# Optimization experiments

Measured on AMD Instinct MI355X. Metric: run time of the kernel, lower is better.

The kernel has to match this reference:

```python
"""Hybrid bidirectional encoder block with parallel head groups (Hymba-style).

One layer:
  h  = RMSNorm(x)
  z  = h @ W_in                       -> [q | k | v | u] column partition
  ya = 2-D neighbourhood attention(q, k, v)   (16 heads x 64, QK-norm, 2-D rel-pos bias)
  ys = bidirectional S5 (u)           (64 channel groups x 16, 64-dim complex state per group) + GELU + GLU
  x  = x + concat(RMSNorm(ya), RMSNorm(ys)) @ W_out
  x  = x + SwiGLU(RMSNorm(x))

Inputs: x [BATCH, SEQ, D_MODEL] float32 plus per-layer parameters stacked on a leading DEPTH axis.
Output: [BATCH, SEQ, D_MODEL].
"""
import math
import jax, jax.numpy as jnp
from jax import lax

D_MODEL = 2048
BATCH = 4
SEQ = 4096
DEPTH = 1

GRID_W = 64
WIN_H = 8
WIN_W = 16
ATTN_WIDTH = D_MODEL // 2
SSM_WIDTH = D_MODEL - ATTN_WIDTH
MIX_WIDTH = ATTN_WIDTH + SSM_WIDTH
HEAD_DIM = 64
N_HEADS = ATTN_WIDTH // HEAD_DIM
SSM_GROUP_CH = 16
SSM_GROUPS = SSM_WIDTH // SSM_GROUP_CH
SSM_STATE = 64
N_DIRS = 2
D_FF = ((8 * D_MODEL + 3 * 256 - 1) // (3 * 256)) * 256
IN_WIDTH = 3 * ATTN_WIDTH + SSM_WIDTH
RMS_EPS = 1e-6
NEG_INF = -1e30


def rmsnorm(x, g):
    xf = x.astype(jnp.float32)
    y = xf * lax.rsqrt(jnp.mean(xf * xf, axis=-1, keepdims=True) + RMS_EPS)
    return (y * g.astype(jnp.float32)).astype(x.dtype)


def neighbourhood_attention(q, k, v, q_gain, k_gain, rpb):
    """q,k,v: [B, S, H, Dh]; rpb: [H, 2*WIN_H-1, 2*WIN_W-1]. Returns [B, S, H*Dh]."""
    b, s, h, dh = q.shape
    rows = s // GRID_W
    kh = min(WIN_H, rows)
    q = rmsnorm(q, q_gain)
    k = rmsnorm(k, k_gain)
    qg = q.reshape(b, rows, GRID_W, h, dh)
    kg = k.reshape(b, rows, GRID_W, h, dh)
    vg = v.reshape(b, rows, GRID_W, h, dh)
    r_idx = jnp.arange(rows)
    row_start = jnp.clip(r_idx - kh // 2, 0, rows - kh)
    key_rows = row_start[:, None] + jnp.arange(kh)[None, :]
    k_blk = kg[:, key_rows]
    v_blk = vg[:, key_rows]
    c_idx = jnp.arange(GRID_W)
    col_start = jnp.clip(c_idx - WIN_W // 2, 0, GRID_W - WIN_W)
    col_in = (c_idx[None, :] >= col_start[:, None]) & (c_idx[None, :] < col_start[:, None] + WIN_W)
    dr_idx = key_rows - r_idx[:, None] + (WIN_H - 1)
    dc_idx = jnp.clip(c_idx[None, :] - c_idx[:, None], -(WIN_W - 1), WIN_W - 1) + (WIN_W - 1)
    bias = rpb[:, dr_idx[:, None, :, None], dc_idx[None, :, None, :]].astype(jnp.float32)
    scale = 1.0 / math.sqrt(dh)
    scores = jnp.einsum('brqhd,brikhd->bhrqik', qg, k_blk).astype(jnp.float32) * scale
    scores = jnp.where(col_in[None, None, None, :, None, :], scores + bias[None], NEG_INF)
    p = jax.nn.softmax(scores.reshape(b, h, rows, GRID_W, kh * GRID_W), axis=-1)
    p = p.reshape(b, h, rows, GRID_W, kh, GRID_W).astype(v.dtype)
    out = jnp.einsum('bhrqik,brikhd->brqhd', p, v_blk)
    return out.reshape(b, s, h * dh)


def _linear_recurrence(e1, e2):
    a1, b1 = e1
    a2, b2 = e2
    return a2 * a1, a2 * b1 + b2


def s5_bidirectional(u, a_re, a_im, b_re, b_im, c_re, c_im, log_step, d_skip, w_glu, b_glu):
    """u: [B, S, SSM_WIDTH]. a_*: [2, G, P]; b_*: [2, G, P, C]; c_*: [2, G, C, P];
    log_step: [2, G]; d_skip: [SSM_WIDTH]; w_glu: [SSM_WIDTH, SSM_WIDTH]; b_glu: [SSM_WIDTH]."""
    b, s, _ = u.shape
    ug = u.astype(jnp.float32).reshape(b, s, SSM_GROUPS, SSM_GROUP_CH)
    uc = lax.complex(ug, jnp.zeros_like(ug))
    y = jnp.zeros_like(ug)
    for d in range(N_DIRS):
        lam = lax.complex(jnp.minimum(a_re[d].astype(jnp.float32), -1e-4), a_im[d].astype(jnp.float32))
        dt = jnp.exp(log_step[d].astype(jnp.float32))[:, None]
        lam_bar = jnp.exp(lam * dt)
        b_mat = lax.complex(b_re[d].astype(jnp.float32), b_im[d].astype(jnp.float32))
        b_bar = ((lam_bar - 1.0) / lam)[:, :, None] * b_mat
        c_mat = lax.complex(c_re[d].astype(jnp.float32), c_im[d].astype(jnp.float32))
        bu = jnp.einsum('bsgc,gpc->bsgp', uc, b_bar)
        a_seq = jnp.broadcast_to(lam_bar[None, None], (1, s, SSM_GROUPS, SSM_STATE))
        _, states = lax.associative_scan(_linear_recurrence, (a_seq, bu), reverse=(d == 1), axis=1)
        y = y + jnp.real(jnp.einsum('bsgp,gcp->bsgc', states, c_mat))
    y = y.reshape(b, s, SSM_WIDTH) + d_skip.astype(jnp.float32) * ug.reshape(b, s, SSM_WIDTH)
    y = jax.nn.gelu(y.astype(u.dtype))
    return y * jax.nn.sigmoid(y @ w_glu + b_glu)


def setup_inputs(seed: int = 0) -> dict:
    key = jax.random.key(seed)
    ks = jax.random.split(key, 24)
    f32 = jnp.float32
    L, G, P, C = DEPTH, SSM_GROUPS, SSM_STATE, SSM_GROUP_CH
    nrm = lambda k, shp, sc: jax.random.normal(k, shp, f32) * sc
    a_im_base = jnp.pi * jnp.arange(P, dtype=f32)
    return {
        "x": jax.random.normal(ks[0], (BATCH, SEQ, D_MODEL), f32),
        "g_mix": 1.0 + nrm(ks[1], (L, D_MODEL), 0.05),
        "w_in": nrm(ks[2], (L, D_MODEL, IN_WIDTH), D_MODEL ** -0.5),
        "q_gain": 1.0 + nrm(ks[3], (L, HEAD_DIM), 0.05),
        "k_gain": 1.0 + nrm(ks[4], (L, HEAD_DIM), 0.05),
        "rpb": nrm(ks[5], (L, N_HEADS, 2 * WIN_H - 1, 2 * WIN_W - 1), 0.5),
        "ssm_a_re": -0.5 + nrm(ks[6], (L, N_DIRS, G, P), 0.01),
        "ssm_a_im": a_im_base + nrm(ks[7], (L, N_DIRS, G, P), 0.01),
        "ssm_b_re": nrm(ks[8], (L, N_DIRS, G, P, C), (2 * C) ** -0.5),
        "ssm_b_im": nrm(ks[9], (L, N_DIRS, G, P, C), (2 * C) ** -0.5),
        "ssm_c_re": nrm(ks[10], (L, N_DIRS, G, C, P), (2 * P) ** -0.5),
        "ssm_c_im": nrm(ks[11], (L, N_DIRS, G, C, P), (2 * P) ** -0.5),
        "ssm_log_step": jax.random.uniform(ks[12], (L, N_DIRS, G), f32, math.log(1e-3), math.log(1e-1)),
        "ssm_d": nrm(ks[13], (L, SSM_WIDTH), 1.0),
        "w_glu": nrm(ks[14], (L, SSM_WIDTH, SSM_WIDTH), SSM_WIDTH ** -0.5),
        "b_glu": nrm(ks[15], (L, SSM_WIDTH), 0.02),
        "g_out_attn": 1.0 + nrm(ks[16], (L, ATTN_WIDTH), 0.05),
        "g_out_ssm": 1.0 + nrm(ks[17], (L, SSM_WIDTH), 0.05),
        "w_out": nrm(ks[18], (L, MIX_WIDTH, D_MODEL), MIX_WIDTH ** -0.5),
        "g_ffn": 1.0 + nrm(ks[19], (L, D_MODEL), 0.05),
        "w_ffn_gate": nrm(ks[20], (L, D_MODEL, D_FF), D_MODEL ** -0.5),
        "w_ffn_up": nrm(ks[21], (L, D_MODEL, D_FF), D_MODEL ** -0.5),
        "w_ffn_down": nrm(ks[22], (L, D_FF, D_MODEL), D_FF ** -0.5),
    }


def reference(x, g_mix, w_in, q_gain, k_gain, rpb, ssm_a_re, ssm_a_im, ssm_b_re, ssm_b_im,
              ssm_c_re, ssm_c_im, ssm_log_step, ssm_d, w_glu, b_glu, g_out_attn, g_out_ssm,
              w_out, g_ffn, w_ffn_gate, w_ffn_up, w_ffn_down):
    b, s, _ = x.shape
    for l in range(DEPTH):
        h = rmsnorm(x, g_mix[l])
        z = h @ w_in[l]
        q, k, v, u = jnp.split(z, [ATTN_WIDTH, 2 * ATTN_WIDTH, 3 * ATTN_WIDTH], axis=-1)
        q = q.reshape(b, s, N_HEADS, HEAD_DIM)
        k = k.reshape(b, s, N_HEADS, HEAD_DIM)
        v = v.reshape(b, s, N_HEADS, HEAD_DIM)
        ya = neighbourhood_attention(q, k, v, q_gain[l], k_gain[l], rpb[l])
        ys = s5_bidirectional(u, ssm_a_re[l], ssm_a_im[l], ssm_b_re[l], ssm_b_im[l],
                              ssm_c_re[l], ssm_c_im[l], ssm_log_step[l], ssm_d[l],
                              w_glu[l], b_glu[l])
        y = jnp.concatenate([rmsnorm(ya, g_out_attn[l]), rmsnorm(ys, g_out_ssm[l])], axis=-1)
        x = x + y @ w_out[l]
        h = rmsnorm(x, g_ffn[l])
        x = x + (jax.nn.silu(h @ w_ffn_gate[l]) * (h @ w_ffn_up[l])) @ w_ffn_down[l]
    return x
```

## Files before the change

### kernel.hip

```cpp
#include <hip/hip_runtime.h>
#include <cstdio>
#include <cstdint>

#define DUP_PHASE (-1)
#ifndef MK_N_LAUNCHES
#define MK_N_LAUNCHES 1
#endif

#define GAS __attribute__((address_space(1)))
#define LAS __attribute__((address_space(3)))
typedef unsigned short bf16_t;
typedef short bf16x8 __attribute__((ext_vector_type(8)));
typedef short s16x4 __attribute__((ext_vector_type(4)));
typedef float f32x4 __attribute__((ext_vector_type(4)));
typedef float f32x2 __attribute__((ext_vector_type(2)));
typedef unsigned u32x4 __attribute__((ext_vector_type(4)));
typedef unsigned u32x2 __attribute__((ext_vector_type(2)));

constexpr int BATCH = 4, SEQ = 4096, DM = 2048, M = BATCH * SEQ;
constexpr int AW = 1024, SW = 1024, NH = 16, HD = 64, NQKV = 3 * AW, INW = 4096, DFF = 5632;
constexpr int GRIDW = 64, NROWS = SEQ / GRIDW;
constexpr int SG = 64, SC = 16, SP = 64;
constexpr int CL = 32, NCH = SEQ / CL, RCH = M / CL;
constexpr int KS5 = CL * SC + 256;
// ... 94 lines not shown
    if (!S.next(0, cur)) return;
    f32x4 acc[2][2][4][2];
#pragma unroll
    for (int a = 0; a < 2; ++a)
#pragma unroll
        for (int b = 0; b < 2; ++b)
#pragma unroll
            for (int m = 0; m < 4; ++m)
#pragma unroll
                for (int n = 0; n < 2; ++n) acc[a][b][m][n] = (f32x4){0.f, 0.f, 0.f, 0.f};
    bf16x8 At[4][2], B0[2][2], B1[2][2];
    const char* cA = (const char*)g.A + ((size_t)cur.g * g.sA + (size_t)cur.pm * BM * g.lda + (size_t)cur.kh * K) * 2;
    const char* cB = (const char*)g.Bt + ((size_t)cur.g * g.sB + (size_t)cur.pn * BM * g.ldb + (size_t)cur.kh * K) * 2;
    PG8_STAGE(PG8_SB(0, 0), cB, voffB); PG8_STAGE(PG8_SB(0, 1), cB + hstepB, voffB); PG8_STAGE(PG8_SA(0, 0), cA, voffA); PG8_STAGE(PG8_SA(0, 1), cA + hstepA, voffA);
    if (wr == 1) PG8_BAR;
    PG8_WAIT_V(2); PG8_BAR;
    PG8_STAGE(PG8_SB(1, 0), cB + kstep, voffB); PG8_STAGE(PG8_SA(1, 0), cA + kstep, voffA); PG8_STAGE(PG8_SB(1, 1), cB + hstepB + kstep, voffB);
    PG8_WAIT_V(6); PG8_BAR;
    for (;;) {
        const bool has_next = S.next(ui + 1, nxt);
        const char* nA = has_next ? (const char*)g.A + ((size_t)nxt.g * g.sA + (size_t)nxt.pm * BM * g.lda + (size_t)nxt.kh * K) * 2 : cA;
        const char* nB = has_next ? (const char*)g.Bt + ((size_t)nxt.g * g.sB + (size_t)nxt.pn * BM * g.ldb + (size_t)nxt.kh * K) * 2 : cB;
        for (int t = 0; t < nt; t += 2) {
            const bool last = (t == nt - 2);
            const char* a1 = cA + (size_t)(t + 1) * kstep;
            const char* a2 = last ? nA : cA + (size_t)(t + 2) * kstep; const char* b2 = last ? nB : cB + (size_t)(t + 2) * kstep;
            const char* a3 = a2 + kstep; const char* b3 = b2 + kstep;
            PG8_LDB(B0, 0, 0); PG8_LDB(B1, 0, 1); PG8_SCHED; PG8_LDA(At, 0, 0); PG8_STAGE(PG8_SA(1, 1), a1 + hstepA, voffA);
            PG8_WAIT_V(8); PG8_WAIT_L(0); PG8_BAR; PG8_MMA(0, 0, At, B0); PG8_MMA(0, 1, At, B1); PG8_BAR; PG8_SCHED;
            PG8_LDA(At, 0, 1); PG8_STAGE(PG8_SB(0, 0), b2, voffB); PG8_STAGE(PG8_SB(0, 1), b2 + hstepB, voffB); PG8_STAGE(PG8_SA(0, 0), a2, voffA);
            PG8_WAIT_V(8); PG8_WAIT_L(0); PG8_BAR; PG8_MMA(1, 0, At, B0); PG8_MMA(1, 1, At, B1); PG8_BAR; PG8_SCHED;
            PG8_LDB(B0, 1, 0); PG8_LDB(B1, 1, 1); PG8_SCHED; PG8_LDA(At, 1, 0); PG8_STAGE(PG8_SA(0, 1), a2 + hstepA, voffA);
            PG8_WAIT_V(8); PG8_WAIT_L(0); PG8_BAR; PG8_MMA(0, 0, At, B0); PG8_MMA(0, 1, At, B1); PG8_BAR; PG8_SCHED;
            PG8_LDA(At, 1, 1); PG8_STAGE(PG8_SB(1, 0), b3, voffB); PG8_STAGE(PG8_SB(1, 1), b3 + hstepB, voffB); PG8_STAGE(PG8_SA(1, 0), a3, voffA);
            PG8_WAIT_V(8); PG8_WAIT_L(0); PG8_BAR; PG8_MMA(1, 0, At, B0); PG8_MMA(1, 1, At, B1); PG8_BAR; PG8_SCHED;
        }
        if (wr == 0) PG8_BAR;
        E(acc, cur, wr, wc, fr, fq);
        if (!has_next) break;
        if (!(Epi::KSPLIT && cur.kh == 0)) {
#pragma unroll
        for (int a = 0; a < 2; ++a)
#pragma unroll
            for (int b = 0; b < 2; ++b)
#pragma unroll
                for (int m = 0; m < 4; ++m)
#pragma unroll
                    for (int n = 0; n < 2; ++n) acc[a][b][m][n] = (f32x4){0.f, 0.f, 0.f, 0.f};
        }
        cur = nxt; cA = nA; cB = nB; ++ui;
        if (wr == 1) PG8_BAR;
    }
    PG8_WAIT_V(0);
    PG8_BAR;
#undef PG8_SA
#undef PG8_SB
#undef PG8_STAGE
#undef PG8_LDA
#undef PG8_LDB
#undef PG8_MMA
#undef PG8_WAIT_V
#undef PG8_WAIT_L
#undef PG8_BAR
#undef PG8_SCHED
}

__device__ __forceinline__ u32x4 pack8(const f32x4 a, const f32x4 b) { u32x4 w; w.x = cvt_pk_bf16(a[0], a[1]); w.y = cvt_pk_bf16(a[2], a[3]); w.z = cvt_pk_bf16(b[0], b[1]); w.w = cvt_pk_bf16(b[2], b[3]); return w; }

struct EpiZ {
    static constexpr bool PERM = true, KSPLIT = false;
    bf16_t* QKV; bf16_t* A5; const float* qg; const float* kg; LAS float* X;
    __device__ __forceinline__ void operator()(f32x4 (&acc)[2][2][4][2], const Unit& u, int wr, int wc, int fr, int fq) const {
        if (u.pn < 8) {
#pragma unroll
            for (int ai = 0; ai < 2; ++ai)
#pragma unroll
                for (int m = 0; m < 4; ++m)
#pragma unroll
                    for (int bj = 0; bj < 2; ++bj) { const f32x4 a0 = acc[ai][bj][m][0], a1 = acc[ai][bj][m][1];
                        float ss = (a0[0] * a0[0] + a0[1] * a0[1]) + (a0[2] * a0[2] + a0[3] * a0[3]) + (a1[0] * a1[0] + a1[1] * a1[1]) + (a1[2] * a1[2] + a1[3] * a1[3]);
                        ss += __shfl_xor(ss, 16); ss += __shfl_xor(ss, 32);
                        if (fq == 0) X[(ai * HALF + wr * 64 + m * 16 + fr) * 8 + bj * 4 + wc] = ss; }
            asm volatile("s_waitcnt lgkmcnt(0)" ::: "memory"); __builtin_amdgcn_s_barrier(); asm volatile("" ::: "memory");
            const float* gp = (u.pn < 4 ? qg : kg) + ((wc & 1) * 32 + 8 * fq); const float gs = u.pn < 4 ? 0.125f : 1.0f;
            const f32x4 g0 = *(const f32x4*)gp * gs, g1 = *(const f32x4*)(gp + 4) * gs;
#pragma unroll
            for (int ai = 0; ai < 2; ++ai)
#pragma unroll
                for (int m = 0; m < 4; ++m) { const int rl = ai * HALF + wr * 64 + m * 16 + fr, row = u.pm * BM + rl;
#pragma unroll
                    for (int bj = 0; bj < 2; ++bj) { const f32x2 pr = *(const LAS f32x2*)(X + rl * 8 + bj * 4 + (wc & 2)); const float rn = __builtin_amdgcn_rsqf((pr.x + pr.y) * (1.0f / HD) + RMS_EPS);
                        const int c8 = u.pn * BM + bj * HALF + wc * 32 + 8 * fq;
                        *(u32x4*)(QKV + (size_t)row * NQKV + c8) = pack8(acc[ai][bj][m][0] * g0 * rn, acc[ai][bj][m][1] * g1 * rn); } }
            return;
        }
#pragma unroll
        for (int ai = 0; ai < 2; ++ai)
#pragma unroll
            for (int m = 0; m < 4; ++m) { const int row = u.pm * BM + ai * HALF + wr * 64 + m * 16 + fr;
#pragma unroll
                for (int bj = 0; bj < 2; ++bj) { const int c8 = u.pn * BM + bj * HALF + wc * 32 + 8 * fq; const u32x4 w = pack8(acc[ai][bj][m][0], acc[ai][bj][m][1]);
                    if (u.pn < 12) *(u32x4*)(QKV + (size_t)row * NQKV + c8) = w;
                    else { const int ch = c8 - NQKV, gg = ch >> 4, c0 = ch & 15, R = row >> 5, s = row & 31; *(u32x4*)(A5 + ((size_t)gg * RCH + R) * KS5 + s * SC + c0) = w; } } }
    }
};
struct EpiE {
    static constexpr bool PERM = false, KSPLIT = false;
    float* E;
    __device__ __forceinline__ void operator()(f32x4 (&acc)[2][2][4][2], const Unit& u, int wr, int wc, int fr, int fq) const {
#pragma unroll
        for (int ai = 0; ai < 2; ++ai)
#pragma unroll
            for (int m = 0; m < 4; ++m) { const int R = u.pm * BM + ai * HALF + wr * 64 + m * 16 + fr; float* rowp = E + ((size_t)u.g * RCH + R) * 256 + wc * 32 + 4 * fq;
#pragma unroll
                for (int bj = 0; bj < 2; ++bj)
#pragma unroll
                    for (int n = 0; n < 2; ++n) *(f32x4*)(rowp + bj * HALF + n * 16) = acc[ai][bj][m][n]; }
    }
};
struct EpiS5Out {
    static constexpr bool PERM = true, KSPLIT = false;
    bf16_t* Yg;
    __device__ __forceinline__ void operator()(f32x4 (&acc)[2][2][4][2], const Unit& u, int wr, int wc, int fr, int fq) const {
#pragma unroll
        for (int ai = 0; ai < 2; ++ai)
#pragma unroll
            for (int m = 0; m < 4; ++m) { const int R = u.pm * BM + ai * HALF + wr * 64 + m * 16 + fr;
#pragma unroll
                for (int bj = 0; bj < 2; ++bj) { const int n8 = u.pn * BM + bj * HALF + wc * 32 + 8 * fq, s = n8 >> 4, c0 = n8 & 15;
                    f32x4 v0 = acc[ai][bj][m][0], v1 = acc[ai][bj][m][1];
#pragma unroll
                    for (int e = 0; e < 4; ++e) { v0[e] = gelu_tanh(v0[e]); v1[e] = gelu_tanh(v1[e]); }
                    *(u32x4*)(Yg + (size_t)(R * CL + s) * SW + u.g * SC + c0) = pack8(v0, v1); } }
    }
};
struct EpiGlu {
    static constexpr bool PERM = true, KSPLIT = false;
    const bf16_t* Yg; const float* bias; bf16_t* YAYS; float* ssq4; LAS float* X;
    __device__ __forceinline__ void operator()(f32x4 (&acc)[2][2][4][2], const Unit& u, int wr, int wc, int fr, int fq) const {
        const int c8b = u.pn * BM + wc * 32 + 8 * fq;
        f32x4 bv[2][2];
#pragma unroll
        for (int bj = 0; bj < 2; ++bj)
#pragma unroll
            for (int n = 0; n < 2; ++n) bv[bj][n] = *(const f32x4*)(bias + c8b + bj * HALF + 4 * n);
#pragma unroll
        for (int ai = 0; ai < 2; ++ai) {
            u32x4 yv[4][2];
#pragma unroll
            for (int m = 0; m < 4; ++m)
#pragma unroll
                for (int bj = 0; bj < 2; ++bj) yv[m][bj] = *(const u32x4*)(Yg + (size_t)(u.pm * BM + ai * HALF + wr * 64 + m * 16 + fr) * SW + c8b + bj * HALF);
#pragma unroll
            for (int m = 0; m < 4; ++m) { const int row = u.pm * BM + ai * HALF + wr * 64 + m * 16 + fr; float ss = 0.f;
#pragma unroll
                for (int bj = 0; bj < 2; ++bj) { const int c8 = c8b + bj * HALF; const u32x4 y = yv[m][bj];
                    const f32x4 a0 = acc[ai][bj][m][0] + bv[bj][0], a1 = acc[ai][bj][m][1] + bv[bj][1];
                    f32x4 v0, v1;
                    v0[0] = bf_lo(y.x) * sigmoidf_(a0[0]); v0[1] = bf_hi(y.x) * sigmoidf_(a0[1]); v0[2] = bf_lo(y.y) * sigmoidf_(a0[2]); v0[3] = bf_hi(y.y) * sigmoidf_(a0[3]);
                    v1[0] = bf_lo(y.z) * sigmoidf_(a1[0]); v1[1] = bf_hi(y.z) * sigmoidf_(a1[1]); v1[2] = bf_lo(y.w) * sigmoidf_(a1[2]); v1[3] = bf_hi(y.w) * sigmoidf_(a1[3]);
#pragma unroll
                    for (int e = 0; e < 4; ++e) ss += v0[e] * v0[e] + v1[e] * v1[e];
                    *(u32x4*)(YAYS + (size_t)row * DM + AW + c8) = pack8(v0, v1); }
                ss += __shfl_xor(ss, 16); ss += __shfl_xor(ss, 32);
                if (fq == 0) X[(ai * HALF + wr * 64 + m * 16 + fr) * 4 + wc] = ss; }
            asm volatile("" ::: "memory"); }
        asm volatile("s_waitcnt lgkmcnt(0)" ::: "memory"); __builtin_amdgcn_s_barrier(); asm volatile("" ::: "memory");
// ... 254 lines not shown
                u32x4 wr_, wi_; wr_.x = cvt_pk_bf16(gr[0], gr[1]); wr_.y = cvt_pk_bf16(gr[2], gr[3]); wr_.z = cvt_pk_bf16(gr[4], gr[5]); wr_.w = cvt_pk_bf16(gr[6], gr[7]);
                wi_.x = cvt_pk_bf16(gi[0], gi[1]); wi_.y = cvt_pk_bf16(gi[2], gi[3]); wi_.z = cvt_pk_bf16(gi[4], gi[5]); wi_.w = cvt_pk_bf16(gi[6], gi[7]);
                acc = __builtin_amdgcn_mfma_f32_16x16x32_bf16(__builtin_bit_cast(bf16x8, wr_), Bf[ks], acc, 0, 0, 0);
                acc = __builtin_amdgcn_mfma_f32_16x16x32_bf16(__builtin_bit_cast(bf16x8, wi_), Bf[2 + ks], acc, 0, 0, 0); }
#pragma unroll
            for (int e = 0; e < 4; ++e) Kt[((d * 32 + tau) * 16 + 4 * g4 + e) * 16 + c16] = acc[e]; } } }
    __syncthreads();
    { const int d = q >> 1, ri = q & 1, p = tid >> 3, s0 = (tid & 7) * 4;
      bf16_t* dst = (bf16_t*)(ws + WS_WST) + ((size_t)g * 256 + q * 64 + p) * 512 + s0 * 16;
      float bx_[16], by_[16];
#pragma unroll
      for (int e = 0; e < 16; ++e) { bx_[e] = Bb[(d * 64 + p) * 32 + e]; by_[e] = Bb[(d * 64 + p) * 32 + 16 + e]; }
#pragma unroll
      for (int sp = 0; sp < 4; ++sp) { const int pw = d == 0 ? (CL - 1 - (s0 + sp)) : (s0 + sp); const f32x2 lp = LP[(d * 64 + p) * 33 + pw]; float v[16];
#pragma unroll
          for (int e = 0; e < 16; ++e) v[e] = ri == 0 ? (lp.x * bx_[e] - lp.y * by_[e]) : (lp.x * by_[e] + lp.y * bx_[e]);
          u32x4 w0, w1; w0.x = cvt_pk_bf16(v[0], v[1]); w0.y = cvt_pk_bf16(v[2], v[3]); w0.z = cvt_pk_bf16(v[4], v[5]); w0.w = cvt_pk_bf16(v[6], v[7]);
          w1.x = cvt_pk_bf16(v[8], v[9]); w1.y = cvt_pk_bf16(v[10], v[11]); w1.z = cvt_pk_bf16(v[12], v[13]); w1.w = cvt_pk_bf16(v[14], v[15]);
          *(u32x4*)(dst + sp * 16) = w0; *(u32x4*)(dst + sp * 16 + 8) = w1; } }
    { const int c = tid & 15, s = 8 * q + ((tid >> 4) & 7), hi2 = tid >> 7;
      bf16_t* dst = (bf16_t*)(ws + WS_TW) + ((size_t)g * 512 + s * 16 + c) * KS5;
      const float dsv = dsk[g * SC + c];
#pragma unroll 1
      for (int it = 0; it < 8; ++it) { const int sp = hi2 + 4 * it; f32x4 v[4];
          const LAS f32x4* k0 = (const LAS f32x4*)(Kt + ((sp <= s ? (s - sp) : (32 + sp - s)) * 16 + c) * 16);
#pragma unroll
          for (int e = 0; e < 4; ++e) v[e] = k0[e];
          if (sp == s) { const LAS f32x4* k1 = (const LAS f32x4*)(Kt + (32 * 16 + c) * 16);
#pragma unroll
              for (int e = 0; e < 4; ++e) v[e] += k1[e];
#pragma unroll
              for (int e = 0; e < 4; ++e)
#pragma unroll
                  for (int k = 0; k < 4; ++k) v[e][k] += (c == 4 * e + k) ? dsv : 0.f; }
          u32x4 w0, w1; w0.x = cvt_pk_bf16(v[0][0], v[0][1]); w0.y = cvt_pk_bf16(v[0][2], v[0][3]); w0.z = cvt_pk_bf16(v[1][0], v[1][1]); w0.w = cvt_pk_bf16(v[1][2], v[1][3]);
          w1.x = cvt_pk_bf16(v[2][0], v[2][1]); w1.y = cvt_pk_bf16(v[2][2], v[2][3]); w1.z = cvt_pk_bf16(v[3][0], v[3][1]); w1.w = cvt_pk_bf16(v[3][2], v[3][3]);
          *(u32x4*)(dst + sp * 16) = w0; *(u32x4*)(dst + sp * 16 + 8) = w1; }
      { const int d = hi2 >> 1, ri = hi2 & 1, pw = d == 0 ? (s + 1) : (CL - s);
#pragma unroll 1
        for (int pb = 0; pb < 8; ++pb) { float v[8];
#pragma unroll
            for (int e = 0; e < 8; ++e) { const int p = 8 * pb + e; const f32x2 cm = Cm[(d * 64 + p) * 16 + c], lp = LP[(d * 64 + p) * 33 + pw];
                v[e] = ri == 0 ? (cm.x * lp.x - cm.y * lp.y) : -(cm.x * lp.y + cm.y * lp.x); }
            u32x4 w; w.x = cvt_pk_bf16(v[0], v[1]); w.y = cvt_pk_bf16(v[2], v[3]); w.z = cvt_pk_bf16(v[4], v[5]); w.w = cvt_pk_bf16(v[6], v[7]);
            *(u32x4*)(dst + 512 + hi2 * 64 + 8 * pb) = w; } } }
    __syncthreads();
}

__device__ __forceinline__ void p0_prologue(const Args& a, LAS unsigned char* lds, int vcu, int G, int tid) {
    asm volatile("" : "+v"(tid));
    const int wave = __builtin_amdgcn_readfirstlane(tid >> 6), lane = tid & 63;
    unsigned char* ws = a.ws;
    S5Params P5; p0_s5_params(a, (vcu < SG * 4 ? vcu : SG * 4 - 1) >> 2, tid, P5);
    if (vcu & 1) { for (int it = vcu; it < SG * 4; it += G) { if (it != vcu) p0_s5_params(a, it >> 2, tid, P5); p0_s5_tables(a, lds, it >> 2, it & 3, tid, P5); } }
    const int gw = vcu * 8 + wave, NGW = G * 8;
    constexpr int I_IN = (DM / 64) * (INW / 64), I_GL = (SW / 64) * (SW / 64), I_OUT = (DM / 64) * (DM / 64), I_GU = (DM / 64) * (DFF / 64), I_DN = (DFF / 64) * (DM / 64);
    constexpr int NITEMS = I_IN + I_GL + I_OUT + 2 * I_GU + I_DN;
    for (int it = gw; it < NITEMS; it += NGW) {
        int r = it;
        if (r < I_IN) { const int nb = INW / 64, kb = r / nb, n0 = (r % nb) * 64; p0_transpose_item(a.in[I_WIN], INW, nullptr, (bf16_t*)(ws + WS_WIN), DM, n0, kb * 64, n0, lane); continue; } r -= I_IN;
        if (r < I_GL) { const int nb = SW / 64, kb = r / nb, n0 = (r % nb) * 64; p0_transpose_item(a.in[I_WGLU], SW, nullptr, (bf16_t*)(ws + WS_WGLU), SW, n0, kb * 64, n0, lane); continue; } r -= I_GL;
        if (r < I_OUT) { const int nb = DM / 64, kb = r / nb, n0 = (r % nb) * 64, k0 = kb * 64;
            p0_transpose_item(a.in[I_WOUT], DM, k0 < AW ? a.in[I_GOA] : a.in[I_GOS] - AW, (bf16_t*)(ws + WS_WOUT), DM, n0, k0, n0, lane); continue; } r -= I_OUT;
        if (r < 2 * I_GU) { const int up = r >= I_GU; if (up) r -= I_GU; const int nb = DFF / 64, kb = r / nb, n0 = (r % nb) * 64;
            p0_transpose_item(up ? a.in[I_WU] : a.in[I_WG], DFF, a.in[I_GFFN], (bf16_t*)(ws + WS_WGU), DM, 256 * (n0 >> 7) + (n0 & 127) + (up ? 128 : 0), kb * 64, n0, lane); continue; } r -= 2 * I_GU;
        { const int nb = DM / 64, kb = r / nb, n0 = (r % nb) * 64; p0_transpose_item(a.in[I_WD], DM, nullptr, (bf16_t*)(ws + WS_WD), DFF, n0, kb * 64, n0, lane); }
    }
    const float* x = a.in[I_X]; const float* gm = a.in[I_GMIX]; bf16_t* XN = (bf16_t*)(ws + WS_XN);
    for (int m = gw; m < M; m += 2 * NGW) { const int m1 = m + NGW < M ? m + NGW : m;
        const f32x4* xr0 = (const f32x4*)(x + (size_t)m * DM) + lane; const f32x4* xr1 = (const f32x4*)(x + (size_t)m1 * DM) + lane; f32x4 v0[8], v1[8]; float s0 = 0.f, s1 = 0.f;
#pragma unroll
        for (int j = 0; j < 8; ++j) { v0[j] = __builtin_nontemporal_load(xr0 + 64 * j); v1[j] = __builtin_nontemporal_load(xr1 + 64 * j); }
#pragma unroll
        for (int j = 0; j < 8; ++j) { s0 += (v0[j][0] * v0[j][0] + v0[j][1] * v0[j][1]) + (v0[j][2] * v0[j][2] + v0[j][3] * v0[j][3]); s1 += (v1[j][0] * v1[j][0] + v1[j][1] * v1[j][1]) + (v1[j][2] * v1[j][2] + v1[j][3] * v1[j][3]); }
        const float r0 = 1.0f / sqrtf(wave_sum(s0) * (1.0f / DM) + RMS_EPS), r1 = 1.0f / sqrtf(wave_sum(s1) * (1.0f / DM) + RMS_EPS);
        u32x2* o0 = (u32x2*)(XN + (size_t)m * DM) + lane; u32x2* o1 = (u32x2*)(XN + (size_t)m1 * DM) + lane;
#pragma unroll
        for (int j = 0; j < 8; ++j) { const f32x4 gq = ((const f32x4*)gm)[64 * j + lane]; u32x2 w; w.x = cvt_pk_bf16(v0[j][0] * r0 * gq[0], v0[j][1] * r0 * gq[1]); w.y = cvt_pk_bf16(v0[j][2] * r0 * gq[2], v0[j][3] * r0 * gq[3]); o0[64 * j] = w;
            u32x2 w2; w2.x = cvt_pk_bf16(v1[j][0] * r1 * gq[0], v1[j][1] * r1 * gq[1]); w2.y = cvt_pk_bf16(v1[j][2] * r1 * gq[2], v1[j][3] * r1 * gq[3]); o1[64 * j] = w2; }
    }
    if (!(vcu & 1)) { for (int it = vcu; it < SG * 4; it += G) { if (it != vcu) p0_s5_params(a, it >> 2, tid, P5); p0_s5_tables(a, lds, it >> 2, it & 3, tid, P5); } }
}

constexpr int KROW = 144, AROW = 160;
constexpr int AHEAD = 64 * AROW;
constexpr int ABUF = 2 * AHEAD;
constexpr int ATT_RPB_OFF = 2 * ABUF;
static_assert(ATT_RPB_OFF + 16 * 465 * 4 <= MISC_OFF, "attention LDS");

__device__ __forceinline__ void attn_phase(const Args& a, LAS unsigned char* lds, volatile LAS unsigned* MISC, int vcu, int G, int has_g2, int tid) {
    asm volatile("" : "+v"(tid));
    const int wave = __builtin_amdgcn_readfirstlane(tid >> 6), lane = tid & 63, ql = lane & 15, g4 = lane >> 4;
    const bf16_t* QKV = (const bf16_t*)(a.ws + WS_BIG); bf16_t* YAYS = (bf16_t*)(a.ws + WS_YAYS); float* ssqa16 = (float*)(a.ws + WS_SSQA16);
    LAS float* rpbL = (LAS float*)(lds + ATT_RPB_OFF);
    for (int i = tid; i < 16 * 465; i += 512) rpbL[i] = a.in[I_RPB][i];
    const int j = wave & 3, hsel = wave >> 2;
    const int cq = 16 * j + ql, cs = min(max(cq - 8, 0), GRIDW - 16), wb = (j == 0) ? 0 : (j == 1) ? 8 : (j == 2) ? 24 : 32;
    int it_lo, it_hi, it_step = 1;
    if (G == 256) { const int x_ = vcu >> 5, k_ = vcu & 31; if (has_g2) { it_lo = x_ * 256 + 3 * (k_ & 15); it_hi = it_lo + 3; } else { it_lo = x_ * 256 + 48 + 13 * (k_ & 15); it_hi = it_lo + 13; } }
    else { it_lo = vcu; it_hi = BATCH * NROWS * 8; it_step = G; }
#define ATT_FETCH(dst) do { if (tid == 0) { const int nx_ = ((dst) == 20) ? it_lo : item + it_step; MISC[dst] = (unsigned)(nx_ < it_hi ? nx_ : -1); } } while (0)
    int item = 0;
    ATT_FETCH(20);
    __syncthreads();
    item = __builtin_amdgcn_readfirstlane((int)MISC[20]);
    const int skey = tid >> 3, sch = tid & 7;
    const unsigned ldstK = (unsigned)(skey * KROW + sch * 16), ldstV = (unsigned)(skey * AROW + sch * 16);
    u32x4 R[4][2];
#define ATT_SRC(it_, st_, i_) (QKV + ((size_t)((it_) >> 9) * SEQ + 64 * (min(max((((it_) >> 3) & 63) - 4, 0), NROWS - 8) + ((st_) & 7)) + skey) * NQKV + ((st_) < 8 ? AW : 2 * AW) + 64 * (2 * ((it_) & 7) + (i_)) + 8 * sch)
    if (item >= 0) {
#pragma unroll
        for (int p = 0; p < 3; ++p)
#pragma unroll
            for (int i = 0; i < 2; ++i) R[p][i] = *(const u32x4*)ATT_SRC(item, p, i);
    }
    while (item >= 0) {
        const int b = item >> 9, r = (item >> 3) & 63, hp = item & 7, h = 2 * hp + hsel, row_start = min(max(r - 4, 0), NROWS - 8);
        ATT_FETCH(21);
        const size_t tq = (size_t)b * SEQ + 64 * r + cq;
        bf16x8 Qf[2];
        { const u32x4* qp = (const u32x4*)(QKV + tq * NQKV + 64 * h + 8 * g4); Qf[0] = __builtin_bit_cast(bf16x8, qp[0]); Qf[1] = __builtin_bit_cast(bf16x8, qp[4]); }
        const LAS float* bl = rpbL + h * 465 + (row_start - r + 7) * 31 + (wb + 4 * g4 - cq + 15);
        f32x4 S[8][2]; bf16x8 Pf[8]; f32x4 O[4]; float sum = 0.f; int nitem = -1;
#pragma unroll
        for (int dt = 0; dt < 4; ++dt) O[dt] = (f32x4){0.f, 0.f, 0.f, 0.f};
#pragma unroll
        for (int st = 0; st < 16; ++st) {
            LAS unsigned char* buf = lds + (st & 1) * ABUF;
            { const unsigned ld_ = st < 8 ? ldstK : ldstV; *(LAS u32x4*)(buf + ld_) = R[st & 3][0]; *(LAS u32x4*)(buf + AHEAD + ld_) = R[st & 3][1]; }
            if (st + 3 < 16) {
#pragma unroll
                for (int i = 0; i < 2; ++i) R[(st + 3) & 3][i] = *(const u32x4*)ATT_SRC(item, st + 3, i);
            } else if (nitem >= 0) {
#pragma unroll
                for (int i = 0; i < 2; ++i) R[(st + 3) & 3][i] = *(const u32x4*)ATT_SRC(nitem, st + 3 - 16, i);
            }
            asm volatile("s_waitcnt lgkmcnt(0)" ::: "memory"); __builtin_amdgcn_s_barrier(); asm volatile("" ::: "memory");
            if (st == 0) nitem = __builtin_amdgcn_readfirstlane((int)MISC[21]);
            const LAS unsigned char* hb = buf + hsel * AHEAD;
            if (st < 8) {
                const int kr = st;
#pragma unroll
                for (int t = 0; t < 2; ++t) {
                    const LAS unsigned char* kp = hb + (wb + 16 * t + ql) * KROW + g4 * 16;
                    const bf16x8 k0 = *(const LAS bf16x8*)kp, k1 = *(const LAS bf16x8*)(kp + 64);
                    f32x4 acc = (f32x4){0.f, 0.f, 0.f, 0.f};
                    acc = __builtin_amdgcn_mfma_f32_16x16x32_bf16(k0, Qf[0], acc, 0, 0, 0);
                    acc = __builtin_amdgcn_mfma_f32_16x16x32_bf16(k1, Qf[1], acc, 0, 0, 0);
#pragma unroll
                    for (int e = 0; e < 4; ++e) { const int ck = wb + 16 * t + 4 * g4 + e;
                        const float bias = bl[kr * 31 + 16 * t + e];
                        acc[e] = (ck >= cs && ck < cs + 16) ? acc[e] + bias : -1e30f; }
                    S[kr][t] = acc; }
                if (st == 7) {
                    float mx = -1e30f;
#pragma unroll
                    for (int k2 = 0; k2 < 8; ++k2)
#pragma unroll
                        for (int t = 0; t < 2; ++t)
#pragma unroll
                            for (int e = 0; e < 4; ++e) mx = fmaxf(mx, S[k2][t][e]);
                    mx = fmaxf(mx, __shfl_xor(mx, 16)); mx = fmaxf(mx, __shfl_xor(mx, 32));
#pragma unroll
                    for (int k2 = 0; k2 < 8; ++k2) { f32x4 p0, p1;
#pragma unroll
                        for (int e = 0; e < 4; ++e) { p0[e] = fast_exp2((S[k2][0][e] - mx) * 1.44269504089f); p1[e] = fast_exp2((S[k2][1][e] - mx) * 1.44269504089f); sum += p0[e] + p1[e]; }
                        Pf[k2] = __builtin_bit_cast(bf16x8, pg8::pack8(p0, p1)); }
                    sum += __shfl_xor(sum, 16); sum += __shfl_xor(sum, 32);
                }
            } else {
                const int kr = st - 8;
                const LAS unsigned char* rp = hb + (wb + 4 * g4 + ((lane & 15) >> 2)) * AROW + (lane & 3) * 8;
#pragma unroll
                for (int dt = 0; dt < 4; ++dt) {
                    const s16x4 lo = __builtin_amdgcn_ds_read_tr16_b64_v4i16((LAS s16x4*)(rp + dt * 32));
                    const s16x4 hi = __builtin_amdgcn_ds_read_tr16_b64_v4i16((LAS s16x4*)(rp + 16 * AROW + dt * 32));
                    const bf16x8 av = (bf16x8){lo[0], lo[1], lo[2], lo[3], hi[0], hi[1], hi[2], hi[3]};
                    O[dt] = __builtin_amdgcn_mfma_f32_16x16x32_bf16(av, Pf[kr], O[dt], 0, 0, 0); }
            }
        }
        const float inv = fast_rcp(sum); float ssq_acc = 0.f;
        bf16_t* op = YAYS + tq * DM + 64 * h + 4 * g4;
#pragma unroll
        for (int dt = 0; dt < 4; ++dt) { const f32x4 o = O[dt] * inv; ssq_acc += (o[0] * o[0] + o[1] * o[1]) + (o[2] * o[2] + o[3] * o[3]);
            u32x2 w; w.x = cvt_pk_bf16(o[0], o[1]); w.y = cvt_pk_bf16(o[2], o[3]); *(u32x2*)(op + 16 * dt) = w; }
        ssq_acc += __shfl_xor(ssq_acc, 16); ssq_acc += __shfl_xor(ssq_acc, 32);
        if (g4 == 0) ssqa16[tq * 16 + h] = ssq_acc;
        item = nitem;
    }
#undef ATT_FETCH
#undef ATT_SRC
}

__device__ __forceinline__ void scan_chain(const Args& a, int g, int pm, int tid) {
    asm volatile("" : "+v"(tid));
    if (tid >= 256) return;
    const float* E = (const float*)(a.ws + WS_E); bf16_t* A5 = (bf16_t*)(a.ws + WS_A5); const f32x2* LAML = (const f32x2*)(a.ws + WS_LAML);
    const int p = tid & 63, d = (tid >> 6) & 1, b = 2 * pm + (tid >> 7);
    const f32x2 lam = LAML[(g * 2 + d) * SP + p];
    float xr = 0.f, xi = 0.f;
    const size_t R0 = (size_t)g * RCH + b * NCH;
#pragma unroll 1
    for (int rd = 0; rd < NCH / 32; ++rd) { float er[32], ei[32];
#pragma unroll
        for (int j = 0; j < 32; ++j) { const int kk = rd * 32 + j, k = d == 0 ? kk : NCH - 1 - kk; const float* ep = E + (R0 + k) * 256 + d * 128 + p; er[j] = ep[0]; ei[j] = ep[64]; }
#pragma unroll
        for (int j = 0; j < 32; ++j) { const int kk = rd * 32 + j, k = d == 0 ? kk : NCH - 1 - kk;
            bf16_t* ap = A5 + (R0 + k) * KS5 + 512 + d * 128 + p; ap[0] = (bf16_t)(cvt_pk_bf16(xr, 0.f) & 0xffffu); ap[64] = (bf16_t)(cvt_pk_bf16(xi, 0.f) & 0xffffu);
            const float nr = lam.x * xr - lam.y * xi + er[j], ni = lam.x * xi + lam.y * xr + ei[j]; xr = nr; xi = ni; } }
}

__global__ void __launch_bounds__(512, 2) hymba_fwd(Args args) {
    extern __shared__ __attribute__((aligned(16))) unsigned char lds_raw[];
    LAS unsigned char* lds = (LAS unsigned char*)lds_raw;
    volatile LAS unsigned* MISC = (volatile LAS unsigned*)(lds + MISC_OFF);
    const int tid = threadIdx.x;
    const int G = gridDim.x; const int bx = blockIdx.x; const int vcu = (G % 8 == 0) ? (bx % 8) * (G / 8) + bx / 8 : bx;
    unsigned char* ws = args.ws;
    unsigned* ctl = (unsigned*)(ws + WS_CTL);
    for (int u = tid; u < (LDS_BYTES - MISC_OFF) / 4; u += 512) MISC[u] = 0u;
    __syncthreads();
    XcdBarrier bar; bar.bar = ctl + CW_BAR; bar.x = 0; bar.st = nullptr;
    if (MK_N_LAUNCHES == 1) bar = xcd_barrier_post(ctl + CW_BAR, MISC + 8);
    const int lo = args.ph_lo, hi = args.ph_hi;
#define IN(k) (lo <= (k) && (k) < hi)
#define SEAM(k) do { if (IN(k) && IN((k) + 1)) xcd_barrier(bar); } while (0)
    bf16_t* WIN = (bf16_t*)(ws + WS_WIN); bf16_t* WGLU = (bf16_t*)(ws + WS_WGLU); bf16_t* WOUT = (bf16_t*)(ws + WS_WOUT); bf16_t* WGU = (bf16_t*)(ws + WS_WGU); bf16_t* WD = (bf16_t*)(ws + WS_WD);
    bf16_t* WST = (bf16_t*)(ws + WS_WST); bf16_t* TW = (bf16_t*)(ws + WS_TW);
    bf16_t* XN = (bf16_t*)(ws + WS_XN); bf16_t* YG = (bf16_t*)(ws + WS_XN); bf16_t* XB = (bf16_t*)(ws + WS_XN);
    bf16_t* QKV = (bf16_t*)(ws + WS_BIG); bf16_t* A5 = (bf16_t*)(ws + WS_A5); float* E = (float*)(ws + WS_E); bf16_t* HB = (bf16_t*)(ws + WS_BIG);
    bf16_t* YAYS = (bf16_t*)(ws + WS_YAYS);
    float* ssqa16 = (float*)(ws + WS_SSQA16); float* ssqa = (float*)(ws + WS_SSQA); float* ssqs4 = (float*)(ws + WS_SSQS4); float* ssqx8 = (float*)(ws + WS_SSQX8);
    LAS float* XL = (LAS float*)(lds + RING_BYTES);

#define REP(k) _Pragma("unroll") for (int rep_ = (DUP_PHASE == (k)) ? 0 : 1; rep_ < 2; ++rep_)
#define ALPHA ((rep_ == 0 && args.dup >= 0) ? 0.0f : 1.0f)
    if (IN(0)) { REP(0) { p0_prologue(args, lds, vcu, G, tid); __syncthreads(); } SEAM(0); }
    if (IN(1)) {
        pg8::Gemm g{XN, WIN, DM, DM, DM, 0, 0}; pg8::StaticOrder S; S.init(M, INW, G, bx);
        pg8::EpiZ Ep{QKV, A5, args.in[I_QG], args.in[I_KG], XL};
        REP(1) pg8::gemm_phase(lds, g, S, Ep);
        SEAM(1);
    }
    if (IN(2)) {
        for (int cidx = bx; cidx < 2 * SG; cidx += G) { const int g_ = cidx >> 1, pm_ = cidx & 1;
            { pg8::Gemm g{A5, WST, KS5, 512, 512, (size_t)RCH * KS5, (size_t)256 * 512}; pg8::ListOrder S; S.n = 1; S.u0.pm = pm_; S.u0.pn = 0; S.u0.g = g_; S.u0.kh = 0; S.u1 = S.u0;
              pg8::EpiE Ep{E};
              pg8::gemm_phase(lds, g, S, Ep); }
            asm volatile("s_waitcnt vmcnt(0)" ::: "memory"); __syncthreads();
            scan_chain(args, g_, pm_, tid);
            asm volatile("s_waitcnt vmcnt(0)" ::: "memory"); __syncthreads();
            { pg8::Gemm g{A5, TW, KS5, KS5, KS5, (size_t)RCH * KS5, (size_t)512 * KS5}; pg8::ListOrder S; S.n = 2; S.u0.pm = pm_; S.u0.pn = 0; S.u0.g = g_; S.u0.kh = 0; S.u1 = S.u0; S.u1.pn = 1;
              pg8::EpiS5Out Ep{YG};
              pg8::gemm_phase(lds, g, S, Ep); }
        }
        __syncthreads();
        attn_phase(args, lds, MISC, vcu, G, bx < 2 * SG ? 1 : 0, tid);
        SEAM(2);
    }
    if (IN(3)) {
        pg8::Gemm g{YG, WGLU, SW, SW, SW, 0, 0}; pg8::StaticOrder S; S.init(M, SW, G, bx);
        for (int t = vcu * 512 + tid; t < M; t += G * 512) { const f32x4* p = (const f32x4*)(ssqa16 + (size_t)t * 16); const f32x4 s0 = p[0], s1 = p[1], s2 = p[2], s3 = p[3];
            const f32x4 sv = (s0 + s1) + (s2 + s3); ssqa[t] = (sv[0] + sv[1]) + (sv[2] + sv[3]); }
        REP(3) { pg8::EpiGlu Ep{YG, args.in[I_BGLU], YAYS, ssqs4, XL}; pg8::gemm_phase(lds, g, S, Ep); }
        SEAM(3);
    }
    if (IN(4)) {
        pg8::Gemm g{YAYS, WOUT, DM, DM, AW, 0, 0}; pg8::SplitKOrder S; S.so.init(M, DM, G, bx);
        REP(4) { pg8::EpiRes1 Ep{args.in[I_X], XB, ssqa, ssqs4, ssqx8, XL}; pg8::gemm_phase(lds, g, S, Ep); }
        SEAM(4);
    }
    if (IN(5)) {
        pg8::Gemm g{XB, WGU, DM, DM, DM, 0, 0}; pg8::StaticOrder S; S.init(M, 2 * DFF, G, bx);
        pg8::EpiSwiGLU Ep{HB, ssqx8};
// ... 34 lines not shown
```

Baseline: 1.499 ms.

## Deepen attention K/V prefetch, fold log2e into scales, drop softmax max

Result: no change. 1.479 ms (-1.4%).

```diff
diff --git a/kernel.hip b/kernel.hip
--- a/kernel.hip
+++ b/kernel.hip
@@ -200,7 +200,7 @@
                         ss += __shfl_xor(ss, 16); ss += __shfl_xor(ss, 32);
                         if (fq == 0) X[(ai * HALF + wr * 64 + m * 16 + fr) * 8 + bj * 4 + wc] = ss; }
             asm volatile("s_waitcnt lgkmcnt(0)" ::: "memory"); __builtin_amdgcn_s_barrier(); asm volatile("" ::: "memory");
-            const float* gp = (u.pn < 4 ? qg : kg) + ((wc & 1) * 32 + 8 * fq); const float gs = u.pn < 4 ? 0.125f : 1.0f;
+            const float* gp = (u.pn < 4 ? qg : kg) + ((wc & 1) * 32 + 8 * fq); const float gs = u.pn < 4 ? 0.125f * 1.44269504089f : 1.0f;
             const f32x4 g0 = *(const f32x4*)gp * gs, g1 = *(const f32x4*)(gp + 4) * gs;
 #pragma unroll
             for (int ai = 0; ai < 2; ++ai)
@@ -621,10 +621,11 @@
     if (!(vcu & 1)) { for (int it = vcu; it < SG * 4; it += G) { if (it != vcu) p0_s5_params(a, it >> 2, tid, P5); p0_s5_tables(a, lds, it >> 2, it & 3, tid, P5); } }
 }
 
+constexpr int ATT_PF = 6;
 constexpr int KROW = 144, AROW = 160;
 constexpr int AHEAD = 64 * AROW;
 constexpr int ABUF = 2 * AHEAD;
-constexpr int ATT_RPB_OFF = 2 * ABUF;
+constexpr int ATT_RPB_OFF = 4 * ABUF;
 static_assert(ATT_RPB_OFF + 16 * 465 * 4 <= MISC_OFF, "attention LDS");
 
 __device__ __forceinline__ void attn_phase(const Args& a, LAS unsigned char* lds, volatile LAS unsigned* MISC, int vcu, int G, int has_g2, int tid) {
@@ -632,11 +633,11 @@
     const int wave = __builtin_amdgcn_readfirstlane(tid >> 6), lane = tid & 63, ql = lane & 15, g4 = lane >> 4;
     const bf16_t* QKV = (const bf16_t*)(a.ws + WS_BIG); bf16_t* YAYS = (bf16_t*)(a.ws + WS_YAYS); float* ssqa16 = (float*)(a.ws + WS_SSQA16);
     LAS float* rpbL = (LAS float*)(lds + ATT_RPB_OFF);
-    for (int i = tid; i < 16 * 465; i += 512) rpbL[i] = a.in[I_RPB][i];
+    for (int i = tid; i < 16 * 465; i += 512) rpbL[i] = a.in[I_RPB][i] * 1.44269504089f;
     const int j = wave & 3, hsel = wave >> 2;
     const int cq = 16 * j + ql, cs = min(max(cq - 8, 0), GRIDW - 16), wb = (j == 0) ? 0 : (j == 1) ? 8 : (j == 2) ? 24 : 32;
-    int it_lo, it_hi, it_step = 1;
-    if (G == 256) { const int x_ = vcu >> 5, k_ = vcu & 31; if (has_g2) { it_lo = x_ * 256 + 3 * (k_ & 15); it_hi = it_lo + 3; } else { it_lo = x_ * 256 + 48 + 13 * (k_ & 15); it_hi = it_lo + 13; } }
+    int it_lo, it_hi, it_step;
+    if (G == 256) { const int x_ = vcu >> 5, k_ = vcu & 15; it_step = 16; if (has_g2) { it_lo = x_ * 256 + 208 + k_; it_hi = x_ * 256 + 256; } else { it_lo = x_ * 256 + k_; it_hi = x_ * 256 + 208; } }
     else { it_lo = vcu; it_hi = BATCH * NROWS * 8; it_step = G; }
 #define ATT_FETCH(dst) do { if (tid == 0) { const int nx_ = ((dst) == 20) ? it_lo : item + it_step; MISC[dst] = (unsigned)(nx_ < it_hi ? nx_ : -1); } } while (0)
     int item = 0;
@@ -645,37 +646,43 @@
     item = __builtin_amdgcn_readfirstlane((int)MISC[20]);
     const int skey = tid >> 3, sch = tid & 7;
     const unsigned ldstK = (unsigned)(skey * KROW + sch * 16), ldstV = (unsigned)(skey * AROW + sch * 16);
-    u32x4 R[4][2];
-#define ATT_SRC(it_, st_, i_) (QKV + ((size_t)((it_) >> 9) * SEQ + 64 * (min(max((((it_) >> 3) & 63) - 4, 0), NROWS - 8) + ((st_) & 7)) + skey) * NQKV + ((st_) < 8 ? AW : 2 * AW) + 64 * (2 * ((it_) & 7) + (i_)) + 8 * sch)
+    u32x4 R[8][2];
+#define ATT_UN(it_) ((((it_) >> 8) << 5) | ((it_) & 31))
+#define ATT_HP(it_) (((it_) >> 5) & 7)
+#define ATT_BASE(it_) (QKV + ((size_t)(ATT_UN(it_) >> 6) * SEQ + 64 * min(max((ATT_UN(it_) & 63) - 4, 0), NROWS - 8) + skey) * NQKV + AW + 128 * ATT_HP(it_) + 8 * sch)
+#define ATT_SRCB(base_, st_, i_) ((base_) + (size_t)((st_) & 7) * 64 * NQKV + ((st_) < 8 ? 0 : AW) + 64 * (i_))
     if (item >= 0) {
 #pragma unroll
-        for (int p = 0; p < 3; ++p)
-#pragma unroll
-            for (int i = 0; i < 2; ++i) R[p][i] = *(const u32x4*)ATT_SRC(item, p, i);
+        for (int p = 0; p <= ATT_PF; ++p)
+#pragma unroll
+            for (int i = 0; i < 2; ++i) R[p][i] = *(const u32x4*)ATT_SRCB(ATT_BASE(item), p, i);
+        *(LAS u32x4*)(lds + ldstK) = R[0][0]; *(LAS u32x4*)(lds + AHEAD + ldstK) = R[0][1];
     }
     while (item >= 0) {
-        const int b = item >> 9, r = (item >> 3) & 63, hp = item & 7, h = 2 * hp + hsel, row_start = min(max(r - 4, 0), NROWS - 8);
+        const int un_ = ATT_UN(item), b = un_ >> 6, r = un_ & 63, hp = ATT_HP(item), h = 2 * hp + hsel, row_start = min(max(r - 4, 0), NROWS - 8);
         ATT_FETCH(21);
         const size_t tq = (size_t)b * SEQ + 64 * r + cq;
         bf16x8 Qf[2];
         { const u32x4* qp = (const u32x4*)(QKV + tq * NQKV + 64 * h + 8 * g4); Qf[0] = __builtin_bit_cast(bf16x8, qp[0]); Qf[1] = __builtin_bit_cast(bf16x8, qp[4]); }
         const LAS float* bl = rpbL + h * 465 + (row_start - r + 7) * 31 + (wb + 4 * g4 - cq + 15);
         f32x4 S[8][2]; bf16x8 Pf[8]; f32x4 O[4]; float sum = 0.f; int nitem = -1;
+        const bf16_t* kcur = ATT_BASE(item); const bf16_t* knxt = kcur;
 #pragma unroll
         for (int dt = 0; dt < 4; ++dt) O[dt] = (f32x4){0.f, 0.f, 0.f, 0.f};
 #pragma unroll
         for (int st = 0; st < 16; ++st) {
-            LAS unsigned char* buf = lds + (st & 1) * ABUF;
-            { const unsigned ld_ = st < 8 ? ldstK : ldstV; *(LAS u32x4*)(buf + ld_) = R[st & 3][0]; *(LAS u32x4*)(buf + AHEAD + ld_) = R[st & 3][1]; }
-            if (st + 3 < 16) {
-#pragma unroll
-                for (int i = 0; i < 2; ++i) R[(st + 3) & 3][i] = *(const u32x4*)ATT_SRC(item, st + 3, i);
-            } else if (nitem >= 0) {
-#pragma unroll
-                for (int i = 0; i < 2; ++i) R[(st + 3) & 3][i] = *(const u32x4*)ATT_SRC(nitem, st + 3 - 16, i);
+            LAS unsigned char* buf = lds + (st & 3) * ABUF;
+            { LAS unsigned char* wb_ = lds + ((st + 1) & 3) * ABUF; const unsigned ld_ = ((st + 1) & 15) < 8 ? ldstK : ldstV;
+              *(LAS u32x4*)(wb_ + ld_) = R[(st + 1) & 7][0]; *(LAS u32x4*)(wb_ + AHEAD + ld_) = R[(st + 1) & 7][1]; }
+            if (st + 1 + ATT_PF < 16) {
+#pragma unroll
+                for (int i = 0; i < 2; ++i) R[(st + 1 + ATT_PF) & 7][i] = *(const u32x4*)ATT_SRCB(kcur, st + 1 + ATT_PF, i);
+            } else {
+#pragma unroll
+                for (int i = 0; i < 2; ++i) R[(st + 1 + ATT_PF) & 7][i] = *(const u32x4*)ATT_SRCB(knxt, st + 1 + ATT_PF - 16, i);
             }
             asm volatile("s_waitcnt lgkmcnt(0)" ::: "memory"); __builtin_amdgcn_s_barrier(); asm volatile("" ::: "memory");
-            if (st == 0) nitem = __builtin_amdgcn_readfirstlane((int)MISC[21]);
+            if (st == 0) { nitem = __builtin_amdgcn_readfirstlane((int)MISC[21]); const int ni_ = nitem >= 0 ? nitem : item; knxt = ATT_BASE(ni_); }
             const LAS unsigned char* hb = buf + hsel * AHEAD;
             if (st < 8) {
                 const int kr = st;
@@ -692,18 +699,10 @@
                         acc[e] = (ck >= cs && ck < cs + 16) ? acc[e] + bias : -1e30f; }
                     S[kr][t] = acc; }
                 if (st == 7) {
-                    float mx = -1e30f;
-#pragma unroll
-                    for (int k2 = 0; k2 < 8; ++k2)
-#pragma unroll
-                        for (int t = 0; t < 2; ++t)
-#pragma unroll
-                            for (int e = 0; e < 4; ++e) mx = fmaxf(mx, S[k2][t][e]);
-                    mx = fmaxf(mx, __shfl_xor(mx, 16)); mx = fmaxf(mx, __shfl_xor(mx, 32));
 #pragma unroll
                     for (int k2 = 0; k2 < 8; ++k2) { f32x4 p0, p1;
 #pragma unroll
-                        for (int e = 0; e < 4; ++e) { p0[e] = fast_exp2((S[k2][0][e] - mx) * 1.44269504089f); p1[e] = fast_exp2((S[k2][1][e] - mx) * 1.44269504089f); sum += p0[e] + p1[e]; }
+                        for (int e = 0; e < 4; ++e) { p0[e] = fast_exp2(S[k2][0][e]); p1[e] = fast_exp2(S[k2][1][e]); sum += p0[e] + p1[e]; }
                         Pf[k2] = __builtin_bit_cast(bf16x8, pg8::pack8(p0, p1)); }
                     sum += __shfl_xor(sum, 16); sum += __shfl_xor(sum, 32);
                 }
@@ -728,7 +727,10 @@
         item = nitem;
     }
 #undef ATT_FETCH
-#undef ATT_SRC
+#undef ATT_BASE
+#undef ATT_SRCB
+#undef ATT_UN
+#undef ATT_HP
 }
 
 __device__ __forceinline__ void scan_chain(const Args& a, int g, int pm, int tid) {
```
